# Performance work log

Hardware: AMD Instinct MI355X
Metric: run time of the kernel (lower is better)

The kernel has to match this reference:

```python
"""Hybrid causal decoder trunk: 4 interleaved layers.

Layer i uses token mixer (i mod 2):
  even layers: multi-head latent attention (low-rank q and kv compression, decoupled rotary key)
  odd layers:  dilated sliding-window attention, three head groups with (window, dilation)
               pairs (128,1), (512,4), (2048,16), merged per position by softmax denominators.
Every layer: x += mixer(rmsnorm(x)); x += conv_ffn(rmsnorm(x)). Final rmsnorm.

Inputs:  x (BATCH, SEQ, D_MODEL) float32, positions (BATCH, SEQ) int32, plus weights.
Output:  (BATCH, SEQ, D_MODEL).
"""
import jax, jax.numpy as jnp
from jax import lax

D_MODEL = 2048
BATCH = 4
SEQ = 4096
DEPTH = 4

N_MIXERS = 2
N_MLA_LAYERS = (DEPTH + N_MIXERS - 1) // N_MIXERS
N_DIL_LAYERS = DEPTH // N_MIXERS

ROPE_THETA = 500000.0
NORM_EPS = 1e-6
ATTN_BLOCK = 128

MLA_HEADS = 16
MLA_Q_RANK = 512
MLA_KV_RANK = 512
MLA_NOPE = 128
MLA_ROPE = 64
MLA_V = 128

DIL_GROUPS = ((128, 1), (512, 4), (2048, 16))
DIL_HEADS = 16
DIL_HEAD_DIM = 128
DIL_ROT = DIL_HEAD_DIM // 4

FFN_HIDDEN = 5632
CONV_WIDTH = 3


def rms_norm(x, g):
    xf = x.astype(jnp.float32)
    y = xf * lax.rsqrt(jnp.mean(xf * xf, axis=-1, keepdims=True) + NORM_EPS)
    return (y * g.astype(jnp.float32)).astype(x.dtype)


def rope(x, positions):
    r = x.shape[-1]
    inv_freq = ROPE_THETA ** (-jnp.arange(0, r, 2, dtype=jnp.float32) / r)
    ang = positions.astype(jnp.float32)[..., None] * inv_freq
    cos = jnp.cos(ang)[:, :, None, :]
    sin = jnp.sin(ang)[:, :, None, :]
    xf = x.astype(jnp.float32)
    x1, x2 = xf[..., : r // 2], xf[..., r // 2:]
    out = jnp.concatenate([x1 * cos - x2 * sin, x2 * cos + x1 * sin], axis=-1)
    return out.astype(x.dtype)


def partial_rope(x, positions):
    return jnp.concatenate([rope(x[..., :DIL_ROT], positions), x[..., DIL_ROT:]], axis=-1)


def dense_causal_attention(q, k, v, scale):
    B, S, H, Dk = q.shape
    nb = S // ATTN_BLOCK
    qb = q.reshape(B, nb, ATTN_BLOCK, H, Dk).transpose(1, 0, 2, 3, 4)
    k_idx = jnp.arange(S)
    starts = jnp.arange(nb) * ATTN_BLOCK

    def one_block(args):
        q_blk, start = args
        s = jnp.einsum('bqhd,bkhd->bhqk', q_blk, k, preferred_element_type=jnp.float32) * scale
        q_idx = start + jnp.arange(ATTN_BLOCK)
        mask = k_idx[None, :] <= q_idx[:, None]
        s = jnp.where(mask, s, -jnp.inf)
        p = jax.nn.softmax(s, axis=-1).astype(v.dtype)
        return jnp.einsum('bhqk,bkhd->bqhd', p, v)

    out = lax.map(one_block, (qb, starts))
    return out.transpose(1, 0, 2, 3, 4).reshape(B, S, H, v.shape[-1])


def mla_mixer(h, positions, wq_a, q_norm, wq_b, wkv_a, kv_norm, wkv_b, wo):
    B, S, _ = h.shape
    q = (rms_norm(h @ wq_a, q_norm) @ wq_b).reshape(B, S, MLA_HEADS, MLA_NOPE + MLA_ROPE)
    q_nope, q_pe = q[..., :MLA_NOPE], rope(q[..., MLA_NOPE:], positions)
    kv_a = h @ wkv_a
    c_kv = kv_a[..., :MLA_KV_RANK]
    k_pe = rope(kv_a[..., None, MLA_KV_RANK:], positions)
    kv = (rms_norm(c_kv, kv_norm) @ wkv_b).reshape(B, S, MLA_HEADS, MLA_NOPE + MLA_V)
    k_nope, v = kv[..., :MLA_NOPE], kv[..., MLA_NOPE:]
    q_full = jnp.concatenate([q_nope, q_pe], axis=-1)
    k_full = jnp.concatenate(
        [k_nope, jnp.broadcast_to(k_pe, (B, S, MLA_HEADS, MLA_ROPE))], axis=-1)
    o = dense_causal_attention(q_full, k_full, v, (MLA_NOPE + MLA_ROPE) ** -0.5)
    return o.reshape(B, S, MLA_HEADS * MLA_V) @ wo


def dilated_group_attention(q, k, v, window, dilation, scale):
    """Causal dilated window: query t attends to t, t-d, t-2d, ..., t-window.
    Keys are gathered by stride (residue classes mod d), then a banded block
    window of span window//d is applied inside each residue class.
    Returns output (B, S, H, hd) and log softmax denominator (B, S, H)."""
    B, S, H, hd = q.shape
    span = window // dilation
    L = S // dilation
    nb = -(-L // ATTN_BLOCK)
    Lp = nb * ATTN_BLOCK
    Q = ATTN_BLOCK

    def to_residue(t):
        t = t.reshape(B, L, dilation, H, hd).transpose(0, 2, 1, 3, 4).reshape(B * dilation, L, H, hd)
        t = jnp.pad(t, ((0, 0), (0, Lp - L), (0, 0), (0, 0)))
        return t.reshape(B * dilation, nb, Q, H, hd)

    def with_prev(t):
        prev = jnp.pad(t[:, :-1], ((0, 0), (1, 0), (0, 0), (0, 0), (0, 0)))
        return jnp.concatenate([prev, t], axis=2)

    qr = to_residue(q)
    kb = with_prev(to_residue(k))
    vb = with_prev(to_residue(v))
    s = jnp.einsum('nbqhd,nbkhd->nbhqk', qr, kb, preferred_element_type=jnp.float32) * scale
    qi = jnp.arange(Q)[:, None]
    ki = jnp.arange(2 * Q)[None, :]
    dist = qi + Q - ki
    band = (dist >= 0) & (dist <= span)
    has_prev = (jnp.arange(nb) > 0)[:, None, None] | (ki >= Q)[None]
    mask = band[None] & has_prev
    s = jnp.where(mask[None, :, None], s, -jnp.inf)
    lse = jax.nn.logsumexp(s, axis=-1)
    p = jnp.exp(s - lse[..., None]).astype(v.dtype)
    o = jnp.einsum('nbhqk,nbkhd->nbqhd', p, vb)
    o = o.reshape(B * dilation, Lp, H, hd)[:, :L]
    o = o.reshape(B, dilation, L, H, hd).transpose(0, 2, 1, 3, 4).reshape(B, S, H, hd)
    lse = lse.transpose(0, 1, 3, 2).reshape(B * dilation, Lp, H)[:, :L]
    lse = lse.reshape(B, dilation, L, H).transpose(0, 2, 1, 3).reshape(B, S, H)
    return o, lse


def dilated_mixer(h, positions, w_in, wo):
    B, S, _ = h.shape
    G = len(DIL_GROUPS)
    qkv = (h @ w_in).reshape(B, S, G, 3, DIL_HEADS, DIL_HEAD_DIM)
    outs, lses = [], []
    for g, (window, dilation) in enumerate(DIL_GROUPS):
        q = partial_rope(qkv[:, :, g, 0], positions)
        k = partial_rope(qkv[:, :, g, 1], positions)
        v = qkv[:, :, g, 2]
        o, l = dilated_group_attention(q, k, v, window, dilation, DIL_HEAD_DIM ** -0.5)
        outs.append(o)
        lses.append(l)
    alpha = jax.nn.softmax(jnp.stack(lses), axis=0)
    o = jnp.einsum('gbsh,gbshd->bshd', alpha, jnp.stack(outs).astype(jnp.float32)).astype(h.dtype)
    return o.reshape(B, S, DIL_HEADS * DIL_HEAD_DIM) @ wo


def conv_ffn(h, w_up, conv_w, conv_b, w_down):
    S = h.shape[1]
    u = h @ w_up
    up = jnp.pad(u, ((0, 0), (CONV_WIDTH - 1, 0), (0, 0)))
    c = conv_b + up[:, 0:S] * conv_w[0]
    for j in range(1, CONV_WIDTH):
        c = c + up[:, j:j + S] * conv_w[j]
    gate, val = c[..., :FFN_HIDDEN], c[..., FFN_HIDDEN:]
    return (jax.nn.silu(gate) * val) @ w_down


def setup_inputs(seed: int = 0) -> dict:
    key = jax.random.key(seed)
    ks = iter(jax.random.split(key, 32))

    def w(shape, fan_in):
        return jax.random.normal(next(ks), shape, jnp.float32) * fan_in ** -0.5

    def gain(shape):
        return 1.0 + 0.01 * jax.random.normal(next(ks), shape, jnp.float32)

    NA, ND = N_MLA_LAYERS, N_DIL_LAYERS
    G = len(DIL_GROUPS)
    return {
        "x": jax.random.normal(next(ks), (BATCH, SEQ, D_MODEL), jnp.float32),
        "positions": jnp.broadcast_to(jnp.arange(SEQ, dtype=jnp.int32), (BATCH, SEQ)),
        "attn_norm": gain((DEPTH, D_MODEL)),
        "ffn_norm": gain((DEPTH, D_MODEL)),
        "final_norm": gain((D_MODEL,)),
        "mla_wq_a": w((NA, D_MODEL, MLA_Q_RANK), D_MODEL),
        "mla_q_norm": gain((NA, MLA_Q_RANK)),
        "mla_wq_b": w((NA, MLA_Q_RANK, MLA_HEADS * (MLA_NOPE + MLA_ROPE)), MLA_Q_RANK),
        "mla_wkv_a": w((NA, D_MODEL, MLA_KV_RANK + MLA_ROPE), D_MODEL),
        "mla_kv_norm": gain((NA, MLA_KV_RANK)),
        "mla_wkv_b": w((NA, MLA_KV_RANK, MLA_HEADS * (MLA_NOPE + MLA_V)), MLA_KV_RANK),
        "mla_wo": w((NA, MLA_HEADS * MLA_V, D_MODEL), MLA_HEADS * MLA_V),
        "dil_w_in": w((ND, D_MODEL, G * 3 * DIL_HEADS * DIL_HEAD_DIM), D_MODEL),
        "dil_wo": w((ND, DIL_HEADS * DIL_HEAD_DIM, D_MODEL), DIL_HEADS * DIL_HEAD_DIM),
        "ffn_w_up": w((DEPTH, D_MODEL, 2 * FFN_HIDDEN), D_MODEL),
        "ffn_conv_w": w((DEPTH, CONV_WIDTH, 2 * FFN_HIDDEN), CONV_WIDTH),
        "ffn_conv_b": 0.01 * jax.random.normal(next(ks), (DEPTH, 2 * FFN_HIDDEN), jnp.float32),
        "ffn_w_down": w((DEPTH, FFN_HIDDEN, D_MODEL), FFN_HIDDEN),
    }


def reference(x, positions, attn_norm, ffn_norm, final_norm,
              mla_wq_a, mla_q_norm, mla_wq_b, mla_wkv_a, mla_kv_norm, mla_wkv_b, mla_wo,
              dil_w_in, dil_wo,
              ffn_w_up, ffn_conv_w, ffn_conv_b, ffn_w_down):
    for i in range(DEPTH):
        h = rms_norm(x, attn_norm[i])
        j = i // N_MIXERS
        if i % N_MIXERS == 0:
            x = x + mla_mixer(h, positions, mla_wq_a[j], mla_q_norm[j], mla_wq_b[j],
                              mla_wkv_a[j], mla_kv_norm[j], mla_wkv_b[j], mla_wo[j])
        else:
            x = x + dilated_mixer(h, positions, dil_w_in[j], dil_wo[j])
        h = rms_norm(x, ffn_norm[i])
        x = x + conv_ffn(h, ffn_w_up[i], ffn_conv_w[i], ffn_conv_b[i], ffn_w_down[i])
    return rms_norm(x, final_norm)
```

## Files before the change

kernel.hip:

```cpp
#include <hip/hip_runtime.h>
#include <cstdio>
#include <cstdint>
namespace pg8 {
#define PG8_LAS __attribute__((address_space(3)))
typedef unsigned short bf16_t;
typedef short bf16x8 __attribute__((ext_vector_type(8)));
typedef float f32x4 __attribute__((ext_vector_type(4)));
typedef unsigned u32x4 __attribute__((ext_vector_type(4)));
constexpr int BM = 256, BK = 64, HALF = 128, HTB = HALF * BK * 2  , STAGE_BYTES = 8 * HTB, NXCD = 8, WGM = 8;

__host__ __device__ __forceinline__ int lds_byte(int r, int c) { const int st = (r >> 4) * 2 + (c >> 5), rr = r & 15, cc = c & 31, ob = rr * 64 + cc * 2; return st * 1024 + (ob ^ (((ob >> 9) & 1) << 5)); }
__host__ __device__ __forceinline__ void stage_rc(int b, int& R, int& C) { const int st = b / 1024, sb = b % 1024, swz = sb ^ (((sb >> 9) & 1) << 5); R = (st >> 1) * 16 + swz / 64; C = (st & 1) * 32 + (swz % 64) / 2; }
__host__ __device__ __forceinline__ int perm32(int rho) { const int n = rho >> 4, i = rho & 15; return 8 * (i >> 2) + 4 * n + (i & 3); }

struct Unit { int pm, pn; };
struct Gemm { const bf16_t* A; const bf16_t* Bt; int M, N, K; };

struct StaticOrder {
    int nM, nN, nwg, G, c;
    __host__ __device__ void init(int M, int N, int G_, int c_) { nM = M / BM; nN = N / BM; nwg = nM * nN; G = G_; c = c_; }
    __host__ __device__ __forceinline__ bool next(int i, Unit& u) const {
        const long L = (long)i * G + c; if (L >= nwg) return false;
        int wgid = (int)L; { const int q = nwg / NXCD, r = nwg % NXCD, xcd = wgid % NXCD, off = wgid / NXCD; wgid = (xcd < r ? xcd * (q + 1) : r * (q + 1) + (xcd - r) * q) + off; }
        const int nig = WGM * nN, gid = wgid / nig, fm = gid * WGM, gsz = (nM - fm) < WGM ? (nM - fm) : WGM;
        u.pm = fm + ((wgid % nig) % gsz); u.pn = (wgid % nig) / gsz; return true;
    }
    __device__ __forceinline__ void a_ready(const Unit&) const {}
    __device__ __forceinline__ void done(const Unit&) const {}
};

__device__ __forceinline__ unsigned cvt_pk_bf16(float lo, float hi) { unsigned r; asm volatile("v_cvt_pk_bf16_f32 %0, %1, %2" : "=v"(r) : "v"(lo), "v"(hi)); return r; }
typedef float f32x2 __attribute__((ext_vector_type(2)));
typedef unsigned u32x2 __attribute__((ext_vector_type(2)));
__device__ __forceinline__ u32x4 pack8bf(const f32x4 a, const f32x4 b) { u32x4 w; w.x = cvt_pk_bf16(a[0], a[1]); w.y = cvt_pk_bf16(a[2], a[3]); w.z = cvt_pk_bf16(b[0], b[1]); w.w = cvt_pk_bf16(b[2], b[3]); return w; }
#define PG8_NOPRE struct Pre {}; __device__ __forceinline__ void pre_issue(Pre&, const Unit&, int, int) const {} __device__ __forceinline__ void pre_finish(Pre&, int, int) const {}
struct EpiF32Store {
    PG8_NOPRE
    static constexpr bool PERM = false, AFTER_DRAIN = false;
    float* C; int ldc;
    __device__ __forceinline__ void operator()(const f32x4 (&acc)[2][2][4][2], const Unit& u, int wr, int wc, int fr, int fq, int ui) const {
        const int row0 = u.pm * BM + wr * 64 + fr, col0 = u.pn * BM + wc * 32 + 4 * fq;
#pragma unroll
        for (int ai = 0; ai < 2; ++ai)
#pragma unroll
            for (int m = 0; m < 4; ++m) { float* rowp = C + (size_t)(row0 + ai * HALF + m * 16) * ldc + col0;
#pragma unroll
                for (int bj = 0; bj < 2; ++bj)
#pragma unroll
                    for (int n = 0; n < 2; ++n) *(f32x4*)(rowp + bj * HALF + n * 16) = acc[ai][bj][m][n]; }
    }
};
struct EpiRes {
    PG8_NOPRE
    static constexpr bool PERM = false, AFTER_DRAIN = false;
    const float* base; float* out; int ldc;
    __device__ __forceinline__ void operator()(const f32x4 (&acc)[2][2][4][2], const Unit& u, int wr, int wc, int fr, int fq, int ui) const {
        const int row0 = u.pm * BM + wr * 64 + fr, col0 = u.pn * BM + wc * 32 + 4 * fq;
#pragma unroll
        for (int ai = 0; ai < 2; ++ai) {
            f32x4 bs[4][2][2];
#pragma unroll
            for (int m = 0; m < 4; ++m) { const size_t off = (size_t)(row0 + ai * HALF + m * 16) * ldc + col0;
#pragma unroll
                for (int bj = 0; bj < 2; ++bj)
#pragma unroll
                    for (int n = 0; n < 2; ++n) bs[m][bj][n] = *(const f32x4*)(base + off + bj * HALF + n * 16); }
#pragma unroll
            for (int m = 0; m < 4; ++m) { const size_t off = (size_t)(row0 + ai * HALF + m * 16) * ldc + col0;
#pragma unroll
                for (int bj = 0; bj < 2; ++bj)
#pragma unroll
                    for (int n = 0; n < 2; ++n) *(f32x4*)(out + off + bj * HALF + n * 16) = bs[m][bj][n] + acc[ai][bj][m][n]; }
            asm volatile("" ::: "memory"); }
    }
};

__device__ __forceinline__ float sum_fq(float v) {
    v += __uint_as_float((unsigned)__builtin_amdgcn_ds_swizzle((int)__float_as_uint(v), ((0x10 << 10) | 0x1f)));
    auto rr = __builtin_amdgcn_permlane32_swap(__float_as_uint(v), __float_as_uint(v), false, false);
    return __uint_as_float(rr[0]) + __uint_as_float(rr[1]);
}
__device__ __forceinline__ float sq4(const f32x4 a) { return (a[0] * a[0] + a[1] * a[1]) + (a[2] * a[2] + a[3] * a[3]); }
__device__ __forceinline__ void load_rs(float (&r)[2][4], const PG8_LAS float* rsl, int wr, int fr) {
#pragma unroll
    for (int ai = 0; ai < 2; ++ai)
#pragma unroll
        for (int m = 0; m < 4; ++m) r[ai][m] = rsl[ai * HALF + wr * 64 + m * 16 + fr]; }
struct EpiResN {
    PG8_NOPRE
    static constexpr bool PERM = true, AFTER_DRAIN = false;
    const float* base; float* out; bf16_t* xb; const float* gain; float* ps; int ldc;
    __device__ __forceinline__ void operator()(const f32x4 (&acc)[2][2][4][2], const Unit& u, int wr, int wc, int fr, int fq, int ui) const {
        const int row0 = u.pm * BM + wr * 64 + fr, col0 = u.pn * BM + wc * 32 + 8 * fq;
        f32x4 g[2][2];
#pragma unroll
        for (int bj = 0; bj < 2; ++bj)
#pragma unroll
            for (int n = 0; n < 2; ++n) g[bj][n] = *(const f32x4*)(gain + col0 + bj * HALF + n * 4);
#pragma unroll
        for (int ai = 0; ai < 2; ++ai) {
            f32x4 bs[4][2][2];
#pragma unroll
            for (int m = 0; m < 4; ++m) { const size_t off = (size_t)(row0 + ai * HALF + m * 16) * ldc + col0;
#pragma unroll
                for (int bj = 0; bj < 2; ++bj)
#pragma unroll
                    for (int n = 0; n < 2; ++n) bs[m][bj][n] = *(const f32x4*)(base + off + bj * HALF + n * 4); }
#pragma unroll
            for (int m = 0; m < 4; ++m) { const int row = row0 + ai * HALF + m * 16; const size_t off = (size_t)row * ldc + col0; float q = 0.f;
#pragma unroll
                for (int bj = 0; bj < 2; ++bj) { const f32x4 o0 = bs[m][bj][0] + acc[ai][bj][m][0], o1 = bs[m][bj][1] + acc[ai][bj][m][1]; q += sq4(o0) + sq4(o1);
                    *(f32x4*)(out + off + bj * HALF) = o0; *(f32x4*)(out + off + bj * HALF + 4) = o1;
                    *(u32x4*)(xb + off + bj * HALF) = pack8bf(o0 * g[bj][0], o1 * g[bj][1]); }
                q = sum_fq(q);
                if (fq == 0) ps[(size_t)row * 32 + u.pn * 4 + wc] = q; }
            asm volatile("" ::: "memory"); }
    }
};
struct EpiF32Scaled {
    PG8_NOPRE
    static constexpr bool PERM = false, AFTER_DRAIN = false;
    float* C; int ldc; const PG8_LAS float* rsl;
    __device__ __forceinline__ void operator()(const f32x4 (&acc)[2][2][4][2], const Unit& u, int wr, int wc, int fr, int fq, int ui) const {
        const int row0 = u.pm * BM + wr * 64 + fr, col0 = u.pn * BM + wc * 32 + 4 * fq;
        float r[2][4]; load_rs(r, rsl, wr, fr);
#pragma unroll
        for (int ai = 0; ai < 2; ++ai)
#pragma unroll
            for (int m = 0; m < 4; ++m) { float* rowp = C + (size_t)(row0 + ai * HALF + m * 16) * ldc + col0;
#pragma unroll
                for (int bj = 0; bj < 2; ++bj)
#pragma unroll
                    for (int n = 0; n < 2; ++n) *(f32x4*)(rowp + bj * HALF + n * 16) = acc[ai][bj][m][n] * r[ai][m]; }
    }
};

#define PG8_DPP(old_, src_, ctrl_) __uint_as_float((unsigned)__builtin_amdgcn_update_dpp((int)__float_as_uint(old_), (int)__float_as_uint(src_), (ctrl_), 0xF, 0xF, false))
struct EpiUpConv {
    static constexpr bool PERM = true, AFTER_DRAIN = false;
    bf16_t* ACT; float* HALO; float* FIX; const float* cw; const float* cb;
    PG8_LAS float* xh; PG8_LAS float* cwl; const PG8_LAS float* rsl;
    PG8_NOPRE
    __device__ __forceinline__ void operator()(const f32x4 (&acc_)[2][2][4][2], const Unit& u, int wr, int wc, int fr_, int fq_, int ui) const {
        int fr = fr_, fq = fq_; asm volatile("" : "+v"(fr), "+v"(fq));
        f32x4 (&acc)[2][2][4][2] = const_cast<f32x4 (&)[2][2][4][2]>(acc_);
        { float r[2][4]; load_rs(r, rsl, wr, fr);
#pragma unroll
          for (int ai = 0; ai < 2; ++ai)
// ... 622 lines not shown
    LAS unsigned char* lds;
    volatile LAS unsigned* MISC;
    gu32* ctl;
    int vcu, G;
    float* out; unsigned char* wsb;
};
#define SWZ_XOR(v, m) __uint_as_float((unsigned)__builtin_amdgcn_ds_swizzle((int)__float_as_uint(v), (((m) << 10) | 0x1f)))
__device__ __forceinline__ float xor32(float v) { auto rr = __builtin_amdgcn_permlane32_swap(__float_as_uint(v), __float_as_uint(v), false, false); return __uint_as_float((threadIdx.x & 32) ? rr[0] : rr[1]); }
__device__ __forceinline__ float xor1(float v) { return __uint_as_float((unsigned)__builtin_amdgcn_update_dpp(0, (int)__float_as_uint(v), 0xB1, 0xF, 0xF, true)); }
__device__ __forceinline__ float wave_sum(float v) {
    v += SWZ_XOR(v, 1); v += SWZ_XOR(v, 2); v += SWZ_XOR(v, 4); v += SWZ_XOR(v, 8); v += SWZ_XOR(v, 16);
    auto rr = __builtin_amdgcn_permlane32_swap(__float_as_uint(v), __float_as_uint(v), false, false);
    return __uint_as_float(rr[0]) + __uint_as_float(rr[1]);
}
__device__ __forceinline__ float dot4(const f32x4 a) { return (a.x * a.x + a.y * a.y) + (a.z * a.z + a.w * a.w); }

template <int KIND> __device__ __forceinline__ int dest_row(int n) {
    if constexpr (KIND == 0) return n;
    else if constexpr (KIND == 3) return n < 544 ? n : n + 96;
    else if constexpr (KIND == 4) { const int v = n >= FF, c = v ? n - FF : n; return 256 * (c >> 7) + 128 * v + (c & 127); }
    else if constexpr (KIND == 1) {
        const int h = n / 192, d = n - h * 192;
        if (d < 128) return h * 128 + d;
        const int i = d - 128, t = h >> 2, hh = h & 3;
        return 2048 + 256 * t + 32 * hh + (i < 32 ? i : 128 + (i - 32));
    } else {
        const int g = n / 6144, r = n - g * 6144, t = r >> 11, r2 = r & 2047, h = r2 >> 7, d = r2 & 127;
        if (t == 2) return n;
        const int T = h >> 1, hh = h & 1;
        const int tc = d < 16 ? 16 * hh + d : (d < 32 ? 128 + 16 * hh + (d - 16) : hh * 128 + d);
        return g * 6144 + t * 2048 + T * 256 + tc;
    }
}
template <int KIND> __device__ __forceinline__ void p0_transpose_item(const float* W, int K, int N, bf16* WT, int row_off, LAS float* scr, int item, int lane) {
    const int nblk = N / 32, kb = item / nblk, nb = item - kb * nblk, k0 = 64 * kb, n0 = 32 * nb;
#pragma unroll 8
    for (int i = 0; i < 32; ++i) { const int kk = 2 * i + (lane >> 5); scr[kk * 33 + (lane & 31)] = W[(size_t)(k0 + kk) * N + n0 + (lane & 31)]; }
    LDS_WAIT(); asm volatile("" ::: "memory");
    const int c = lane & 7;
#pragma unroll
    for (int j = 0; j < 4; ++j) { const int n = (lane >> 3) + 8 * j; const LAS float* s = scr + (8 * c) * 33 + n;
        v4u o; o.x = pk2(s[0 * 33], s[1 * 33]); o.y = pk2(s[2 * 33], s[3 * 33]); o.z = pk2(s[4 * 33], s[5 * 33]); o.w = pk2(s[6 * 33], s[7 * 33]);
        *(GAS v4u*)(WT + (size_t)(row_off + dest_row<KIND>(n0 + n)) * K + k0 + 8 * c) = o; }
    LDS_WAIT(); asm volatile("" ::: "memory");
}
__device__ const double kRopeRev[32] = {
    0.15915494309189535, 0.10561541722123227, 0.0700865215877985, 0.046509502471476706, 0.03086376340470123, 0.020481231595318977, 0.013591370636193905, 0.009019250376164549,
    0.005985185712713705, 0.00397177664679776, 0.002635675898667414, 0.001749037788521446, 0.001160663641240061, 0.0007702178288757531, 0.0005111175045375439, 0.00033917820861925017,
    0.00022507907903927653, 0.00014936275542995963, 9.911730936901935e-05, 6.577436917438735e-05, 4.364795279280289e-05, 2.8964835496204437e-05, 1.9221100684944863e-05, 1.2755146204410543e-05,
    8.464330808241401e-06, 5.616940400618127e-06, 3.727408601915352e-06, 2.473512961630074e-06, 1.6414262627950345e-06, 1.0892524995776498e-06, 7.228293068832865e-07, 4.796704226907546e-07};

__device__ __forceinline__ void norm_rows_bf16(Frame& F, const float* src, const float* gain, bf16* dst) {
    LANE_IDS();
    const int gw = F.vcu * NWAVES + wave, NGW = F.G * NWAVES;
    f32x4 g[8];
#pragma unroll
    for (int j = 0; j < 8; ++j) g[j] = *(const f32x4*)(gain + 4 * lane + 256 * j);
    for (int m = gw; m < M; m += NGW) {
        const GAS f32x4* xr = (const GAS f32x4*)(src + (size_t)m * DM) + lane;
        f32x4 v[8]; float s = 0.f;
#pragma unroll
        for (int j = 0; j < 8; ++j) { v[j] = xr[64 * j]; s += dot4(v[j]); }
        const float r = 1.0f / sqrtf(wave_sum(s) * (1.0f / DM) + EPS);
        GAS v2u* o8 = (GAS v2u*)(dst + (size_t)m * DM) + lane;
#pragma unroll
        for (int j = 0; j < 8; ++j) { const f32x4 y = (v[j] * r) * g[j]; v2u w; w.x = pk2(y.x, y.y); w.y = pk2(y.z, y.w); o8[64 * j] = w; }
    }
}
__device__ __forceinline__ void norm_rows_f32_inplace(Frame& F, float* x, const float* gain) {
    LANE_IDS();
    const int gw = F.vcu * NWAVES + wave, NGW = F.G * NWAVES;
    f32x4 g[8];
#pragma unroll
    for (int j = 0; j < 8; ++j) g[j] = *(const f32x4*)(gain + 4 * lane + 256 * j);
    for (int m = gw; m < M; m += NGW) {
        GAS f32x4* xr = (GAS f32x4*)(x + (size_t)m * DM) + lane;
        f32x4 v[8]; float s = 0.f;
#pragma unroll
        for (int j = 0; j < 8; ++j) { v[j] = xr[64 * j]; s += dot4(v[j]); }
        const float r = 1.0f / sqrtf(wave_sum(s) * (1.0f / DM) + EPS);
#pragma unroll
        for (int j = 0; j < 8; ++j) xr[64 * j] = (v[j] * r) * g[j];
    }
}

__device__ __forceinline__ void p0_prologue(Frame& F) {
    LANE_IDS();
    LAS float* scr = (LAS float*)(F.lds + RING_OFF + wave * 16384);
    const int gw = F.vcu * NWAVES + wave, NGW = F.G * NWAVES;
    unsigned char* ws = F.wsb;
    constexpr int I0 = 32 * 16, I1 = 32 * 18, I2 = 8 * 96, I3 = 8 * 128, I4 = 32 * 64, I5 = 32 * 576, I6 = 32 * 64, I7 = 32 * 352, I8 = 88 * 64;
    constexpr int NITEMS = 2 * (I0 + I1 + I2 + I3 + I4 + I5 + I6) + 4 * (I7 + I8);
    for (int it = gw; it < NITEMS; it += NGW) {
        int r = it;
        if (r < 2 * I5) { const int l = r / I5; p0_transpose_item<2>((const float*)karg(12) + (size_t)l * DM * NDIL, DM, NDIL, (bf16*)(ws + WS_WDIL + l * WDIL_STRIDE + WDIL_IN), 0, scr, r - l * I5, lane); continue; } r -= 2 * I5;
        if (r < 4 * I7) { const int l = r / I7; p0_transpose_item<4>((const float*)karg(14) + (size_t)l * DM * NUP, DM, NUP, (bf16*)(ws + WS_WFFN + l * WFFN_STRIDE + WFFN_UP), 0, scr, r - l * I7, lane); continue; } r -= 4 * I7;
        if (r < 4 * I8) { const int l = r / I8; p0_transpose_item<0>((const float*)karg(17) + (size_t)l * FF * DM, FF, DM, (bf16*)(ws + WS_WFFN + l * WFFN_STRIDE + WFFN_DOWN), 0, scr, r - l * I8, lane); continue; } r -= 4 * I8;
        if (r < 2 * I6) { const int l = r / I6; p0_transpose_item<0>((const float*)karg(13) + (size_t)l * DM * DM, DM, DM, (bf16*)(ws + WS_WDIL + l * WDIL_STRIDE + WDIL_WO), 0, scr, r - l * I6, lane); continue; } r -= 2 * I6;
        if (r < 2 * I4) { const int l = r / I4; p0_transpose_item<0>((const float*)karg(11) + (size_t)l * DM * DM, DM, DM, (bf16*)(ws + WS_WMLA + l * WMLA_STRIDE + WMLA_WO), 0, scr, r - l * I4, lane); continue; } r -= 2 * I4;
        if (r < 2 * I3) { const int l = r / I3; p0_transpose_item<0>((const float*)karg(10) + (size_t)l * 512 * NKVB, 512, NKVB, (bf16*)(ws + WS_WMLA + l * WMLA_STRIDE + WMLA_KVB), 0, scr, r - l * I3, lane); continue; } r -= 2 * I3;
        if (r < 2 * I2) { const int l = r / I2; p0_transpose_item<1>((const float*)karg(7) + (size_t)l * 512 * NQB, 512, NQB, (bf16*)(ws + WS_WMLA + l * WMLA_STRIDE + WMLA_QB), 0, scr, r - l * I2, lane); continue; } r -= 2 * I2;
        if (r < 2 * I1) { const int l = r / I1; p0_transpose_item<3>((const float*)karg(8) + (size_t)l * DM * 576, DM, 576, (bf16*)(ws + WS_WMLA + l * WMLA_STRIDE + WMLA_QKVA), 512, scr, r - l * I1, lane); continue; } r -= 2 * I1;
        { const int l = r / I0; p0_transpose_item<0>((const float*)karg(5) + (size_t)l * DM * 512, DM, 512, (bf16*)(ws + WS_WMLA + l * WMLA_STRIDE + WMLA_QKVA), 0, scr, r - l * I0, lane); }
    }
    const int gt = F.vcu * (NWAVES * 64) + tid, NGT = F.G * NWAVES * 64;
    for (int i = gt; i < 2 * 192 * DM / 8; i += NGT) { const int l = i / (192 * DM / 8), e = i - l * (192 * DM / 8), rr = e / (DM / 8), cc = e - rr * (DM / 8), row = rr < 96 ? 1056 + rr : 1184 + (rr - 96);
        *((GAS v4u*)(ws + WS_WMLA + l * WMLA_STRIDE + WMLA_QKVA + (size_t)row * DM * 2) + cc) = (v4u){0u, 0u, 0u, 0u}; }
    const int* pos = (const int*)karg(1);
    for (int i = gt; i < M * 32; i += NGT) { const int row = i >> 5, k = i & 31;
        const double rev = (double)pos[row] * kRopeRev[k]; const float fr = (float)(rev - __builtin_rint(rev));
        const float c = __builtin_amdgcn_cosf(fr), s = __builtin_amdgcn_sinf(fr);
        ((float*)(ws + WS_COSM))[i] = c; ((float*)(ws + WS_SINM))[i] = s;
        if ((k & 1) == 0) { ((float*)(ws + WS_COSD))[row * 16 + (k >> 1)] = c; ((float*)(ws + WS_SIND))[row * 16 + (k >> 1)] = s; } }
    { const int gwv = F.vcu * NWAVES + wave, NGWv = F.G * NWAVES; const float* x = (const float*)karg(0); const float* gain = (const float*)karg(2); bf16* XB = (bf16*)(ws + WS_H); float* ps0 = (float*)(ws + WS_PS);
      f32x4 g[8];
#pragma unroll
      for (int j = 0; j < 8; ++j) g[j] = *(const f32x4*)(gain + 4 * lane + 256 * j);
      for (int m = gwv; m < M; m += NGWv) {
        const GAS f32x4* xr = (const GAS f32x4*)(x + (size_t)m * DM) + lane; f32x4 v[8]; float s = 0.f;
#pragma unroll
        for (int j = 0; j < 8; ++j) { v[j] = xr[64 * j]; s += dot4(v[j]); }
        s = wave_sum(s);
        GAS v2u* o8 = (GAS v2u*)(XB + (size_t)m * DM) + lane;
#pragma unroll
        for (int j = 0; j < 8; ++j) { const f32x4 y = v[j] * g[j]; v2u w; w.x = pk2(y.x, y.y); w.y = pk2(y.z, y.w); o8[64 * j] = w; }
        if (lane < 32) ps0[(size_t)m * 32 + lane] = lane == 0 ? s : 0.f; } }
}

__device__ __forceinline__ void mla_mid(Frame& F, int j) {
    LANE_IDS();
    const int gw = ((int)blockIdx.x - 64) * NWAVES + wave, NGW = (F.G - 64) * NWAVES;
    unsigned char* ws = F.wsb;
    const float* qkva = (const float*)(ws + WS_S + S_QKVA);
    bf16* QN = (bf16*)(ws + WS_S + S_QN); bf16* CK = (bf16*)(ws + WS_S + S_CKVN);
    const float* gq = (const float*)karg(6) + j * 512; const float* gk = (const float*)karg(9) + j * 512;
    f32x4 g1[2], g2[2];
#pragma unroll
    for (int t = 0; t < 2; ++t) { g1[t] = *(const f32x4*)(gq + 4 * lane + 256 * t); g2[t] = *(const f32x4*)(gk + 4 * lane + 256 * t); }
    for (int m = gw; m < M; m += NGW) {
        const float* row = qkva + (size_t)m * NQKVA;
        f32x4 a[2], c[2];
#pragma unroll
        for (int t = 0; t < 2; ++t) { a[t] = *(const GAS f32x4*)(row + 4 * lane + 256 * t); c[t] = *(const GAS f32x4*)(row + 512 + 4 * lane + 256 * t); }
        const float ra = 1.0f / sqrtf(wave_sum(dot4(a[0]) + dot4(a[1])) * (1.0f / 512) + EPS);
        const float rc = 1.0f / sqrtf(wave_sum(dot4(c[0]) + dot4(c[1])) * (1.0f / 512) + EPS);
#pragma unroll
        for (int t = 0; t < 2; ++t) { const f32x4 y = (a[t] * ra) * g1[t], z = (c[t] * rc) * g2[t]; v2u w;
            w.x = pk2(y.x, y.y); w.y = pk2(y.z, y.w); *((GAS v2u*)(QN + (size_t)m * 512 + 256 * t) + lane) = w;
            w.x = pk2(z.x, z.y); w.y = pk2(z.z, z.w); *((GAS v2u*)(CK + (size_t)m * 512 + 256 * t) + lane) = w; }
    }
}

__device__ __forceinline__ void dil_merge(Frame& F) {
    LANE_IDS();
    const int gw = F.vcu * NWAVES + wave, NGW = F.G * NWAVES;
    unsigned char* ws = F.wsb;
    const bf16* OG = (const bf16*)(ws + WS_S + S_OG); const float* LSE = (const float*)(ws + WS_S + S_LSE); bf16* AO = (bf16*)(ws + WS_S + S_AO_DIL);
    for (int m = gw; m < M; m += NGW) {
// ... 104 lines not shown
    const float* cosM = (const float*)(ws + WS_COSM); const float* sinM = (const float*)(ws + WS_SINM);
    const float* cosD = (const float*)(ws + WS_COSD); const float* sinD = (const float*)(ws + WS_SIND);

    p0_prologue(F);
    GRID_BAR();

#define PSP(i) ((float*)(ws + WS_PS + (size_t)(i) * PS_STRIDE))
    const PG8_LAS float* rsl = (const PG8_LAS float*)(F.lds + RSL_OFF);
    const int my_pm = 8 * ((int)blockIdx.x & 7) + (((int)blockIdx.x >> 3) & 7);
    for (int j = 0; j < 2; ++j) {
        {
            RELAUNDER();
            const unsigned char* wl = ws + WS_WMLA + j * WMLA_STRIDE;
            float* QKVA = (float*)(ws + WS_S + S_QKVA); bf16* QN = (bf16*)(ws + WS_S + S_QN); bf16* CK = (bf16*)(ws + WS_S + S_CKVN); bf16* KPE = (bf16*)(ws + WS_S + S_KPE);
            bf16* Q = (bf16*)(ws + WS_S + S_Q); bf16* KV = (bf16*)(ws + WS_S + S_KV); bf16* AO = (bf16*)(ws + WS_S + S_AO_MLA);
            row_scale_table(F, PSP(4 * j), my_pm);
            { pg8::EpiF32Scaled E{QKVA, NQKVA, rsl}; GEMM(pg8::EpiF32Scaled, H, wl + WMLA_QKVA, 1024, DM, E); }
            GRID_BAR();
            if (blockIdx.x < 64) {
                row_scale_table(F, PSP(4 * j), (int)blockIdx.x);
                pg8::Gemm g_{(const bf16*)H, (const bf16*)(wl + WMLA_QKVA), M, NQKVA, DM}; pg8::OneUnit S_{(int)blockIdx.x, 4}; pg8::EpiKpe E{KPE, cosM, sinM, rsl};
                pg8::gemm_phase<pg8::EpiKpe, pg8::OneUnit, true, true>(F.lds + RING_OFF, g_, S_, E);
            } else mla_mid(F, j);
            GRID_BAR();
            { pg8::EpiQMla E{Q, cosM, sinM}; GEMM(pg8::EpiQMla, QN, wl + WMLA_QB, NQB, 512, E); }
            { pg8::EpiKvMla E{KV, KV + (size_t)M * DM}; GEMM(pg8::EpiKvMla, CK, wl + WMLA_KVB, NKVB, 512, E); }
            GRID_BAR();
            RELAUNDER();
            { att::Prm P{NQB, 128, DM, NQB, 64, 0, SEQ, SEQ, 0.07216878364870322f};
              MlaRef R{Q, KV, KPE, AO, F.vcu};
              attn_run<true, false, false, false>((char*)lds + RING_OFF, P, 4, R);
            }
            GRID_BAR();
            { pg8::EpiResN E{j == 0 ? (const float*)karg(0) : (const float*)F.out, F.out, H, (const float*)karg(3) + (2 * j) * DM, PSP(1 + 4 * j), DM}; GEMM(pg8::EpiResN, AO, wl + WMLA_WO, DM, DM, E); }
            GRID_BAR();
        }
        {
            RELAUNDER();
            const int layer = 2 * j; const unsigned char* wl = ws + WS_WFFN + layer * WFFN_STRIDE;
            bf16* ACT = (bf16*)(ws + WS_S + S_ACT);
            row_scale_table(F, PSP(1 + 4 * j), my_pm);
            { pg8::EpiUpConv E{ACT, (float*)(ws + WS_HALO), (float*)(ws + WS_FIX), (const float*)karg(15) + (size_t)layer * 3 * NUP, (const float*)karg(16) + (size_t)layer * NUP,
                               (PG8_LAS float*)(F.lds + XH_OFF), (PG8_LAS float*)(F.lds + CWL_OFF), rsl};
              GEMM(pg8::EpiUpConv, H, wl + WFFN_UP, NUP, DM, E); }
            GRID_BAR();
            { SO S_; S_.init(M, DM, F.G, (int)blockIdx.x); pg8::Unit u_; for (int i = 0; S_.next(i, u_); ++i) ffn_fixup(F, layer, u_.pm);
              asm volatile("s_waitcnt vmcnt(0)" ::: "memory"); __syncthreads(); }
            { pg8::EpiResN E{F.out, F.out, H, (const float*)karg(2) + (2 * j + 1) * DM, PSP(2 + 4 * j), DM}; GEMM(pg8::EpiResN, ACT, wl + WFFN_DOWN, DM, FF, E); }
            GRID_BAR();
        }
        {
            RELAUNDER();
            const unsigned char* wl = ws + WS_WDIL + j * WDIL_STRIDE;
            bf16* QKV = (bf16*)(ws + WS_S + S_QKV); bf16* OG = (bf16*)(ws + WS_S + S_OG); float* LSE = (float*)(ws + WS_S + S_LSE); bf16* AO = (bf16*)(ws + WS_S + S_AO_DIL);
            row_scale_table(F, PSP(2 + 4 * j), my_pm);
            { pg8::EpiQkvDil E{QKV, cosD, sinD, rsl}; GEMM(pg8::EpiQkvDil, H, wl + WDIL_IN, NDIL, DM, E); }
            GRID_BAR();
#pragma unroll 1
            for (int g = 0; g < 3; ++g) { const int d = 1 << (2 * g);
              att::Prm P{128, 128, 128, 0, 0, 1, SEQ / d, 129, 0.08838834764831845f};
              DilRef R{QKV, OG, LSE, F.vcu, g};
              attn_run<false, true, true, true>((char*)lds + RING_OFF, P, 4, R);
            }
            GRID_BAR();
            dil_merge(F);
            GRID_BAR();
            { pg8::EpiResN E{F.out, F.out, H, (const float*)karg(3) + (2 * j + 1) * DM, PSP(3 + 4 * j), DM}; GEMM(pg8::EpiResN, AO, wl + WDIL_WO, DM, DM, E); }
            GRID_BAR();
        }
        {
            RELAUNDER();
            const int layer = 2 * j + 1; const unsigned char* wl = ws + WS_WFFN + layer * WFFN_STRIDE;
            bf16* ACT = (bf16*)(ws + WS_S + S_ACT);
            row_scale_table(F, PSP(3 + 4 * j), my_pm);
            { pg8::EpiUpConv E{ACT, (float*)(ws + WS_HALO), (float*)(ws + WS_FIX), (const float*)karg(15) + (size_t)layer * 3 * NUP, (const float*)karg(16) + (size_t)layer * NUP,
                               (PG8_LAS float*)(F.lds + XH_OFF), (PG8_LAS float*)(F.lds + CWL_OFF), rsl};
              GEMM(pg8::EpiUpConv, H, wl + WFFN_UP, NUP, DM, E); }
            GRID_BAR();
            { SO S_; S_.init(M, DM, F.G, (int)blockIdx.x); pg8::Unit u_; for (int i = 0; S_.next(i, u_); ++i) ffn_fixup(F, layer, u_.pm);
              asm volatile("s_waitcnt vmcnt(0)" ::: "memory"); __syncthreads(); }
            if (j == 0) { pg8::EpiResN E{F.out, F.out, H, (const float*)karg(2) + 2 * DM, PSP(4), DM}; GEMM(pg8::EpiResN, ACT, wl + WFFN_DOWN, DM, FF, E); }
            else { pg8::EpiRes E{F.out, F.out, DM}; GEMM(pg8::EpiRes, ACT, wl + WFFN_DOWN, DM, FF, E); }
            GRID_BAR();
        }
    }
    RELAUNDER();
    norm_rows_f32_inplace(F, F.out, (const float*)karg(4));
#undef PSP
#undef ws
#undef RELAUNDER
#undef GEMM
#undef GEMMR
#undef GRID_BAR
}

extern "C" void kernel_launch(void* const* d_in, const int* in_sizes, int n_in, void* d_out, int out_size, void* d_ws, size_t ws_size, hipStream_t stream) {
    static int grid = 0;
    if (grid == 0) {
        if (n_in != 18 || in_sizes[0] != M * DM || out_size != M * DM || ws_size < WS_END) {
            fprintf(stderr, "kernel_launch: shape / workspace mismatch (n_in %d, in0 %d, out %d, ws %zu, need %zu); nothing launched\n", n_in, n_in > 0 ? in_sizes[0] : -1, out_size, ws_size, (size_t)WS_END); grid = -1; return; }
        int dev = 0, cus = 0, per_cu = 0;
        if (hipGetDevice(&dev) != hipSuccess || hipDeviceGetAttribute(&cus, hipDeviceAttributeMultiprocessorCount, dev) != hipSuccess) { grid = -1; return; }
        if (hipFuncSetAttribute((const void*)fwd_kernel, hipFuncAttributeMaxDynamicSharedMemorySize, LDS_BYTES) != hipSuccess) { fprintf(stderr, "kernel_launch: hipFuncSetAttribute failed\n"); grid = -1; return; }
        if (hipOccupancyMaxActiveBlocksPerMultiprocessor(&per_cu, (const void*)fwd_kernel, NWAVES * 64, LDS_BYTES) != hipSuccess || per_cu < 1) fprintf(stderr, "kernel_launch: occupancy query reports %d\n", per_cu);
        (void)hipGetLastError();
        if (cus < 256) { fprintf(stderr, "kernel_launch: built for a 256-CU device, found %d CUs; nothing launched\n", cus); grid = -1; return; }
        grid = 256;
    }
    if (grid < 0) return;
    if (hipMemsetAsync((char*)d_ws + WS_CTL, 0, CTL_ZERO_BYTES, stream) != hipSuccess) return;
    Args a{};
    for (int i = 0; i < 18; ++i) a.in[i] = d_in[i];
    a.out = (float*)d_out; a.ws = (unsigned char*)d_ws;
    hipLaunchKernelGGL(fwd_kernel, dim3(grid), dim3(NWAVES * 64), LDS_BYTES, stream, a);
}
// ... 1 lines not shown
```

Baseline: 9.390 ms.

## Keep residual stream in bf16 and fold norm gains into transposed weights

The residual-add epilogues now read and write the residual stream only as packed bf16 in the H buffer, instead of reading and writing an fp32 copy and also writing a gain-scaled bf16 copy. The RMSNorm gains are multiplied into the weight rows during the one-time weight transpose, so epilogues and the initial input pass no longer load gains. Only the last down-projection writes fp32 output. This cuts global memory traffic in every residual GEMM epilogue, at the cost of accumulating the residual in bf16, which loses precision across layers.

```diff
diff --git a/kernel.hip b/kernel.hip
--- a/kernel.hip
+++ b/kernel.hip
@@ -50,30 +50,6 @@
                     for (int n = 0; n < 2; ++n) *(f32x4*)(rowp + bj * HALF + n * 16) = acc[ai][bj][m][n]; }
     }
 };
-struct EpiRes {
-    PG8_NOPRE
-    static constexpr bool PERM = false, AFTER_DRAIN = false;
-    const float* base; float* out; int ldc;
-    __device__ __forceinline__ void operator()(const f32x4 (&acc)[2][2][4][2], const Unit& u, int wr, int wc, int fr, int fq, int ui) const {
-        const int row0 = u.pm * BM + wr * 64 + fr, col0 = u.pn * BM + wc * 32 + 4 * fq;
-#pragma unroll
-        for (int ai = 0; ai < 2; ++ai) {
-            f32x4 bs[4][2][2];
-#pragma unroll
-            for (int m = 0; m < 4; ++m) { const size_t off = (size_t)(row0 + ai * HALF + m * 16) * ldc + col0;
-#pragma unroll
-                for (int bj = 0; bj < 2; ++bj)
-#pragma unroll
-                    for (int n = 0; n < 2; ++n) bs[m][bj][n] = *(const f32x4*)(base + off + bj * HALF + n * 16); }
-#pragma unroll
-            for (int m = 0; m < 4; ++m) { const size_t off = (size_t)(row0 + ai * HALF + m * 16) * ldc + col0;
-#pragma unroll
-                for (int bj = 0; bj < 2; ++bj)
-#pragma unroll
-                    for (int n = 0; n < 2; ++n) *(f32x4*)(out + off + bj * HALF + n * 16) = bs[m][bj][n] + acc[ai][bj][m][n]; }
-            asm volatile("" ::: "memory"); }
-    }
-};
 
 __device__ __forceinline__ float sum_fq(float v) {
     v += __uint_as_float((unsigned)__builtin_amdgcn_ds_swizzle((int)__float_as_uint(v), ((0x10 << 10) | 0x1f)));
@@ -86,34 +62,54 @@
     for (int ai = 0; ai < 2; ++ai)
 #pragma unroll
         for (int m = 0; m < 4; ++m) r[ai][m] = rsl[ai * HALF + wr * 64 + m * 16 + fr]; }
-struct EpiResN {
+__device__ __forceinline__ void unpack8bf(const u32x4 w, f32x4& a, f32x4& b) {
+    a = (f32x4){__uint_as_float(w.x << 16), __uint_as_float(w.x & 0xffff0000u), __uint_as_float(w.y << 16), __uint_as_float(w.y & 0xffff0000u)};
+    b = (f32x4){__uint_as_float(w.z << 16), __uint_as_float(w.z & 0xffff0000u), __uint_as_float(w.w << 16), __uint_as_float(w.w & 0xffff0000u)}; }
+template <bool BASE_F32> struct EpiResB {
     PG8_NOPRE
     static constexpr bool PERM = true, AFTER_DRAIN = false;
-    const float* base; float* out; bf16_t* xb; const float* gain; float* ps; int ldc;
+    const float* basef; bf16_t* X; float* ps; int ldc;
     __device__ __forceinline__ void operator()(const f32x4 (&acc)[2][2][4][2], const Unit& u, int wr, int wc, int fr, int fq, int ui) const {
         const int row0 = u.pm * BM + wr * 64 + fr, col0 = u.pn * BM + wc * 32 + 8 * fq;
-        f32x4 g[2][2];
-#pragma unroll
-        for (int bj = 0; bj < 2; ++bj)
-#pragma unroll
-            for (int n = 0; n < 2; ++n) g[bj][n] = *(const f32x4*)(gain + col0 + bj * HALF + n * 4);
 #pragma unroll
         for (int ai = 0; ai < 2; ++ai) {
-            f32x4 bs[4][2][2];
+            f32x4 bs[4][2][2]; u32x4 bx[4][2];
 #pragma unroll
             for (int m = 0; m < 4; ++m) { const size_t off = (size_t)(row0 + ai * HALF + m * 16) * ldc + col0;
 #pragma unroll
-                for (int bj = 0; bj < 2; ++bj)
-#pragma unroll
-                    for (int n = 0; n < 2; ++n) bs[m][bj][n] = *(const f32x4*)(base + off + bj * HALF + n * 4); }
+                for (int bj = 0; bj < 2; ++bj) {
+                    if constexpr (BASE_F32) { bs[m][bj][0] = *(const f32x4*)(basef + off + bj * HALF); bs[m][bj][1] = *(const f32x4*)(basef + off + bj * HALF + 4); }
+                    else bx[m][bj] = *(const u32x4*)(X + off + bj * HALF); } }
 #pragma unroll
             for (int m = 0; m < 4; ++m) { const int row = row0 + ai * HALF + m * 16; const size_t off = (size_t)row * ldc + col0; float q = 0.f;
 #pragma unroll
-                for (int bj = 0; bj < 2; ++bj) { const f32x4 o0 = bs[m][bj][0] + acc[ai][bj][m][0], o1 = bs[m][bj][1] + acc[ai][bj][m][1]; q += sq4(o0) + sq4(o1);
-                    *(f32x4*)(out + off + bj * HALF) = o0; *(f32x4*)(out + off + bj * HALF + 4) = o1;
-                    *(u32x4*)(xb + off + bj * HALF) = pack8bf(o0 * g[bj][0], o1 * g[bj][1]); }
+                for (int bj = 0; bj < 2; ++bj) { f32x4 x0, x1;
+                    if constexpr (BASE_F32) { x0 = bs[m][bj][0]; x1 = bs[m][bj][1]; } else unpack8bf(bx[m][bj], x0, x1);
+                    const f32x4 o0 = x0 + acc[ai][bj][m][0], o1 = x1 + acc[ai][bj][m][1]; q += sq4(o0) + sq4(o1);
+                    *(u32x4*)(X + off + bj * HALF) = pack8bf(o0, o1); }
                 q = sum_fq(q);
                 if (fq == 0) ps[(size_t)row * 32 + u.pn * 4 + wc] = q; }
+            asm volatile("" ::: "memory"); }
+    }
+};
+struct EpiResLast {
+    PG8_NOPRE
+    static constexpr bool PERM = true, AFTER_DRAIN = false;
+    const bf16_t* X; float* out; int ldc;
+    __device__ __forceinline__ void operator()(const f32x4 (&acc)[2][2][4][2], const Unit& u, int wr, int wc, int fr, int fq, int ui) const {
+        const int row0 = u.pm * BM + wr * 64 + fr, col0 = u.pn * BM + wc * 32 + 8 * fq;
+#pragma unroll
+        for (int ai = 0; ai < 2; ++ai) {
+            u32x4 bx[4][2];
+#pragma unroll
+            for (int m = 0; m < 4; ++m) { const size_t off = (size_t)(row0 + ai * HALF + m * 16) * ldc + col0;
+#pragma unroll
+                for (int bj = 0; bj < 2; ++bj) bx[m][bj] = *(const u32x4*)(X + off + bj * HALF); }
+#pragma unroll
+            for (int m = 0; m < 4; ++m) { const size_t off = (size_t)(row0 + ai * HALF + m * 16) * ldc + col0;
+#pragma unroll
+                for (int bj = 0; bj < 2; ++bj) { f32x4 x0, x1; unpack8bf(bx[m][bj], x0, x1);
+                    *(f32x4*)(out + off + bj * HALF) = x0 + acc[ai][bj][m][0]; *(f32x4*)(out + off + bj * HALF + 4) = x1 + acc[ai][bj][m][1]; } }
             asm volatile("" ::: "memory"); }
     }
 };
@@ -802,15 +798,17 @@
         return g * 6144 + t * 2048 + T * 256 + tc;
     }
 }
-template <int KIND> __device__ __forceinline__ void p0_transpose_item(const float* W, int K, int N, bf16* WT, int row_off, LAS float* scr, int item, int lane) {
+template <int KIND, bool GAIN> __device__ __forceinline__ void p0_transpose_item(const float* W, const float* gain, int K, int N, bf16* WT, int row_off, LAS float* scr, int item, int lane) {
     const int nblk = N / 32, kb = item / nblk, nb = item - kb * nblk, k0 = 64 * kb, n0 = 32 * nb;
 #pragma unroll 8
     for (int i = 0; i < 32; ++i) { const int kk = 2 * i + (lane >> 5); scr[kk * 33 + (lane & 31)] = W[(size_t)(k0 + kk) * N + n0 + (lane & 31)]; }
     LDS_WAIT(); asm volatile("" ::: "memory");
     const int c = lane & 7;
+    f32x4 g0 = {1.f, 1.f, 1.f, 1.f}, g1 = g0;
+    if constexpr (GAIN) { g0 = *(const f32x4*)(gain + k0 + 8 * c); g1 = *(const f32x4*)(gain + k0 + 8 * c + 4); }
 #pragma unroll
     for (int j = 0; j < 4; ++j) { const int n = (lane >> 3) + 8 * j; const LAS float* s = scr + (8 * c) * 33 + n;
-        v4u o; o.x = pk2(s[0 * 33], s[1 * 33]); o.y = pk2(s[2 * 33], s[3 * 33]); o.z = pk2(s[4 * 33], s[5 * 33]); o.w = pk2(s[6 * 33], s[7 * 33]);
+        v4u o; o.x = pk2(s[0 * 33] * g0.x, s[1 * 33] * g0.y); o.y = pk2(s[2 * 33] * g0.z, s[3 * 33] * g0.w); o.z = pk2(s[4 * 33] * g1.x, s[5 * 33] * g1.y); o.w = pk2(s[6 * 33] * g1.z, s[7 * 33] * g1.w);
         *(GAS v4u*)(WT + (size_t)(row_off + dest_row<KIND>(n0 + n)) * K + k0 + 8 * c) = o; }
     LDS_WAIT(); asm volatile("" ::: "memory");
 }
@@ -863,15 +861,15 @@
     constexpr int NITEMS = 2 * (I0 + I1 + I2 + I3 + I4 + I5 + I6) + 4 * (I7 + I8);
     for (int it = gw; it < NITEMS; it += NGW) {
         int r = it;
-        if (r < 2 * I5) { const int l = r / I5; p0_transpose_item<2>((const float*)karg(12) + (size_t)l * DM * NDIL, DM, NDIL, (bf16*)(ws + WS_WDIL + l * WDIL_STRIDE + WDIL_IN), 0, scr, r - l * I5, lane); continue; } r -= 2 * I5;
-        if (r < 4 * I7) { const int l = r / I7; p0_transpose_item<4>((const float*)karg(14) + (size_t)l * DM * NUP, DM, NUP, (bf16*)(ws + WS_WFFN + l * WFFN_STRIDE + WFFN_UP), 0, scr, r - l * I7, lane); continue; } r -= 4 * I7;
-        if (r < 4 * I8) { const int l = r / I8; p0_transpose_item<0>((const float*)karg(17) + (size_t)l * FF * DM, FF, DM, (bf16*)(ws + WS_WFFN + l * WFFN_STRIDE + WFFN_DOWN), 0, scr, r - l * I8, lane); continue; } r -= 4 * I8;
-        if (r < 2 * I6) { const int l = r / I6; p0_transpose_item<0>((const float*)karg(13) + (size_t)l * DM * DM, DM, DM, (bf16*)(ws + WS_WDIL + l * WDIL_STRIDE + WDIL_WO), 0, scr, r - l * I6, lane); continue; } r -= 2 * I6;
-        if (r < 2 * I4) { const int l = r / I4; p0_transpose_item<0>((const float*)karg(11) + (size_t)l * DM * DM, DM, DM, (bf16*)(ws + WS_WMLA + l * WMLA_STRIDE + WMLA_WO), 0, scr, r - l * I4, lane); continue; } r -= 2 * I4;
-        if (r < 2 * I3) { const int l = r / I3; p0_transpose_item<0>((const float*)karg(10) + (size_t)l * 512 * NKVB, 512, NKVB, (bf16*)(ws + WS_WMLA + l * WMLA_STRIDE + WMLA_KVB), 0, scr, r - l * I3, lane); continue; } r -= 2 * I3;
-        if (r < 2 * I2) { const int l = r / I2; p0_transpose_item<1>((const float*)karg(7) + (size_t)l * 512 * NQB, 512, NQB, (bf16*)(ws + WS_WMLA + l * WMLA_STRIDE + WMLA_QB), 0, scr, r - l * I2, lane); continue; } r -= 2 * I2;
-        if (r < 2 * I1) { const int l = r / I1; p0_transpose_item<3>((const float*)karg(8) + (size_t)l * DM * 576, DM, 576, (bf16*)(ws + WS_WMLA + l * WMLA_STRIDE + WMLA_QKVA), 512, scr, r - l * I1, lane); continue; } r -= 2 * I1;
-        { const int l = r / I0; p0_transpose_item<0>((const float*)karg(5) + (size_t)l * DM * 512, DM, 512, (bf16*)(ws + WS_WMLA + l * WMLA_STRIDE + WMLA_QKVA), 0, scr, r - l * I0, lane); }
+        if (r < 2 * I5) { const int l = r / I5; p0_transpose_item<2, true>((const float*)karg(12) + (size_t)l * DM * NDIL, (const float*)karg(2) + (2 * l + 1) * DM, DM, NDIL, (bf16*)(ws + WS_WDIL + l * WDIL_STRIDE + WDIL_IN), 0, scr, r - l * I5, lane); continue; } r -= 2 * I5;
+        if (r < 4 * I7) { const int l = r / I7; p0_transpose_item<4, true>((const float*)karg(14) + (size_t)l * DM * NUP, (const float*)karg(3) + l * DM, DM, NUP, (bf16*)(ws + WS_WFFN + l * WFFN_STRIDE + WFFN_UP), 0, scr, r - l * I7, lane); continue; } r -= 4 * I7;
+        if (r < 4 * I8) { const int l = r / I8; p0_transpose_item<0, false>((const float*)karg(17) + (size_t)l * FF * DM, nullptr, FF, DM, (bf16*)(ws + WS_WFFN + l * WFFN_STRIDE + WFFN_DOWN), 0, scr, r - l * I8, lane); continue; } r -= 4 * I8;
+        if (r < 2 * I6) { const int l = r / I6; p0_transpose_item<0, false>((const float*)karg(13) + (size_t)l * DM * DM, nullptr, DM, DM, (bf16*)(ws + WS_WDIL + l * WDIL_STRIDE + WDIL_WO), 0, scr, r - l * I6, lane); continue; } r -= 2 * I6;
+        if (r < 2 * I4) { const int l = r / I4; p0_transpose_item<0, false>((const float*)karg(11) + (size_t)l * DM * DM, nullptr, DM, DM, (bf16*)(ws + WS_WMLA + l * WMLA_STRIDE + WMLA_WO), 0, scr, r - l * I4, lane); continue; } r -= 2 * I4;
+        if (r < 2 * I3) { const int l = r / I3; p0_transpose_item<0, false>((const float*)karg(10) + (size_t)l * 512 * NKVB, nullptr, 512, NKVB, (bf16*)(ws + WS_WMLA + l * WMLA_STRIDE + WMLA_KVB), 0, scr, r - l * I3, lane); continue; } r -= 2 * I3;
+        if (r < 2 * I2) { const int l = r / I2; p0_transpose_item<1, false>((const float*)karg(7) + (size_t)l * 512 * NQB, nullptr, 512, NQB, (bf16*)(ws + WS_WMLA + l * WMLA_STRIDE + WMLA_QB), 0, scr, r - l * I2, lane); continue; } r -= 2 * I2;
+        if (r < 2 * I1) { const int l = r / I1; p0_transpose_item<3, true>((const float*)karg(8) + (size_t)l * DM * 576, (const float*)karg(2) + (2 * l) * DM, DM, 576, (bf16*)(ws + WS_WMLA + l * WMLA_STRIDE + WMLA_QKVA), 512, scr, r - l * I1, lane); continue; } r -= 2 * I1;
+        { const int l = r / I0; p0_transpose_item<0, true>((const float*)karg(5) + (size_t)l * DM * 512, (const float*)karg(2) + (2 * l) * DM, DM, 512, (bf16*)(ws + WS_WMLA + l * WMLA_STRIDE + WMLA_QKVA), 0, scr, r - l * I0, lane); }
     }
     const int gt = F.vcu * (NWAVES * 64) + tid, NGT = F.G * NWAVES * 64;
     for (int i = gt; i < 2 * 192 * DM / 8; i += NGT) { const int l = i / (192 * DM / 8), e = i - l * (192 * DM / 8), rr = e / (DM / 8), cc = e - rr * (DM / 8), row = rr < 96 ? 1056 + rr : 1184 + (rr - 96);
@@ -882,10 +880,7 @@
         const float c = __builtin_amdgcn_cosf(fr), s = __builtin_amdgcn_sinf(fr);
         ((float*)(ws + WS_COSM))[i] = c; ((float*)(ws + WS_SINM))[i] = s;
         if ((k & 1) == 0) { ((float*)(ws + WS_COSD))[row * 16 + (k >> 1)] = c; ((float*)(ws + WS_SIND))[row * 16 + (k >> 1)] = s; } }
-    { const int gwv = F.vcu * NWAVES + wave, NGWv = F.G * NWAVES; const float* x = (const float*)karg(0); const float* gain = (const float*)karg(2); bf16* XB = (bf16*)(ws + WS_H); float* ps0 = (float*)(ws + WS_PS);
-      f32x4 g[8];
-#pragma unroll
-      for (int j = 0; j < 8; ++j) g[j] = *(const f32x4*)(gain + 4 * lane + 256 * j);
+    { const int gwv = F.vcu * NWAVES + wave, NGWv = F.G * NWAVES; const float* x = (const float*)karg(0); bf16* XB = (bf16*)(ws + WS_H); float* ps0 = (float*)(ws + WS_PS);
       for (int m = gwv; m < M; m += NGWv) {
         const GAS f32x4* xr = (const GAS f32x4*)(x + (size_t)m * DM) + lane; f32x4 v[8]; float s = 0.f;
 #pragma unroll
@@ -893,7 +888,7 @@
         s = wave_sum(s);
         GAS v2u* o8 = (GAS v2u*)(XB + (size_t)m * DM) + lane;
 #pragma unroll
-        for (int j = 0; j < 8; ++j) { const f32x4 y = v[j] * g[j]; v2u w; w.x = pk2(y.x, y.y); w.y = pk2(y.z, y.w); o8[64 * j] = w; }
+        for (int j = 0; j < 8; ++j) { v2u w; w.x = pk2(v[j].x, v[j].y); w.y = pk2(v[j].z, v[j].w); o8[64 * j] = w; }
         if (lane < 32) ps0[(size_t)m * 32 + lane] = lane == 0 ? s : 0.f; } }
 }
 
@@ -1064,7 +1059,8 @@
               attn_run<true, false, false, false>((char*)lds + RING_OFF, P, 4, R);
             }
             GRID_BAR();
-            { pg8::EpiResN E{j == 0 ? (const float*)karg(0) : (const float*)F.out, F.out, H, (const float*)karg(3) + (2 * j) * DM, PSP(1 + 4 * j), DM}; GEMM(pg8::EpiResN, AO, wl + WMLA_WO, DM, DM, E); }
+            if (j == 0) { pg8::EpiResB<true> E{(const float*)karg(0), H, PSP(1), DM}; GEMM(pg8::EpiResB<true>, AO, wl + WMLA_WO, DM, DM, E); }
+            else { pg8::EpiResB<false> E{nullptr, H, PSP(5), DM}; GEMM(pg8::EpiResB<false>, AO, wl + WMLA_WO, DM, DM, E); }
             GRID_BAR();
         }
         {
@@ -1078,7 +1074,7 @@
             GRID_BAR();
             { SO S_; S_.init(M, DM, F.G, (int)blockIdx.x); pg8::Unit u_; for (int i = 0; S_.next(i, u_); ++i) ffn_fixup(F, layer, u_.pm);
               asm volatile("s_waitcnt vmcnt(0)" ::: "memory"); __syncthreads(); }
-            { pg8::EpiResN E{F.out, F.out, H, (const float*)karg(2) + (2 * j + 1) * DM, PSP(2 + 4 * j), DM}; GEMM(pg8::EpiResN, ACT, wl + WFFN_DOWN, DM, FF, E); }
+            { pg8::EpiResB<false> E{nullptr, H, PSP(2 + 4 * j), DM}; GEMM(pg8::EpiResB<false>, ACT, wl + WFFN_DOWN, DM, FF, E); }
             GRID_BAR();
         }
         {
@@ -1097,7 +1093,7 @@
             GRID_BAR();
             dil_merge(F);
             GRID_BAR();
-            { pg8::EpiResN E{F.out, F.out, H, (const float*)karg(3) + (2 * j + 1) * DM, PSP(3 + 4 * j), DM}; GEMM(pg8::EpiResN, AO, wl + WDIL_WO, DM, DM, E); }
+            { pg8::EpiResB<false> E{nullptr, H, PSP(3 + 4 * j), DM}; GEMM(pg8::EpiResB<false>, AO, wl + WDIL_WO, DM, DM, E); }
             GRID_BAR();
         }
         {
@@ -1111,8 +1107,8 @@
             GRID_BAR();
             { SO S_; S_.init(M, DM, F.G, (int)blockIdx.x); pg8::Unit u_; for (int i = 0; S_.next(i, u_); ++i) ffn_fixup(F, layer, u_.pm);
               asm volatile("s_waitcnt vmcnt(0)" ::: "memory"); __syncthreads(); }
-            if (j == 0) { pg8::EpiResN E{F.out, F.out, H, (const float*)karg(2) + 2 * DM, PSP(4), DM}; GEMM(pg8::EpiResN, ACT, wl + WFFN_DOWN, DM, FF, E); }
-            else { pg8::EpiRes E{F.out, F.out, DM}; GEMM(pg8::EpiRes, ACT, wl + WFFN_DOWN, DM, FF, E); }
+            if (j == 0) { pg8::EpiResB<false> E{nullptr, H, PSP(4), DM}; GEMM(pg8::EpiResB<false>, ACT, wl + WFFN_DOWN, DM, FF, E); }
+            else { pg8::EpiResLast E{H, F.out, DM}; GEMM(pg8::EpiResLast, ACT, wl + WFFN_DOWN, DM, FF, E); }
             GRID_BAR();
         }
     }
```

After: 9.110 ms. 3.0% less time.
